# Kernel optimization log

Measured on AMD Instinct MI355X. Metric: run time of the kernel, lower is better.

## Reference

```python
import math
import jax, jax.numpy as jnp
from jax import lax

D_MODEL = 1024
BATCH = 4
SEQ = 4096
DEPTH = 4

EPS = 1e-6
N_BRANCH = 4
Q_BLOCK = 128

A_PATTERNS = ((128, 1), (512, 4), (2048, 16))
A_GROUPS = len(A_PATTERNS)
A_SLOTS = 6
A_HEAD_DIM = 64
A_HEADS = A_GROUPS * A_SLOTS
A_QKV = A_HEADS * A_HEAD_DIM
A_WIDTH = A_SLOTS * A_HEAD_DIM

B_WIDTH = 384
B_BLOCKS = 6
B_BLOCK_DIM = B_WIDTH // B_BLOCKS
B_CONV = 4
B_CONV_LEFT = 1
B_C = 8.0

C_HEADS = 4
C_HALF = 64
C_VDIM = 2 * C_HALF
C_QK = C_HEADS * 2 * C_HALF
C_WIDTH = C_HEADS * C_VDIM

D_HEADS = 6
D_NOPE = 64
D_ROPE = 32
D_VDIM = 64
D_QLR = 256
D_KVLR = 128
D_WIDTH = D_HEADS * D_VDIM
ROPE_BASE = 10000.0

IN_SPLITS = (
    ("a_q", A_QKV), ("a_k", A_QKV), ("a_v", A_QKV), ("a_g", A_WIDTH),
    ("b_x", B_WIDTH), ("b_g", B_WIDTH),
    ("c_q", C_QK), ("c_k", C_QK), ("c_v", C_WIDTH), ("c_g", C_WIDTH),
    ("d_cq", D_QLR), ("d_ckv", D_KVLR), ("d_kr", D_ROPE), ("d_g", D_WIDTH),
    ("gate", N_BRANCH * D_MODEL),
)
IN_WIDTH = sum(size for _, size in IN_SPLITS)


def rmsnorm(x, g):
    xf = x.astype(jnp.float32)
    y = xf * lax.rsqrt(jnp.mean(xf * xf, axis=-1, keepdims=True) + EPS)
    return (y * g.astype(jnp.float32)).astype(x.dtype)


def alibi_slopes(n):
    return jnp.asarray([2.0 ** (-8.0 * (i + 1) / n) for i in range(n)], dtype=jnp.float32)


def rope_tables(s):
    inv = ROPE_BASE ** (-jnp.arange(0, D_ROPE, 2, dtype=jnp.float32) / D_ROPE)
    ang = jnp.arange(s, dtype=jnp.float32)[:, None] * inv[None, :]
    return jnp.cos(ang), jnp.sin(ang)


def apply_rope(x, cos, sin):
    x1, x2 = jnp.split(x, 2, axis=-1)
    return jnp.concatenate([x1 * cos - x2 * sin, x1 * sin + x2 * cos], axis=-1)


def split_in(p):
    out, off = {}, 0
    for name, size in IN_SPLITS:
        out[name] = p[..., off:off + size]
        off += size
    return out


def dilated_window_attention(q, k, v, window, dilation, slopes):
    b, s, h, dh = q.shape
    n = window // (2 * dilation)
    L = s // dilation
    nb = -(-L // n)
    Lp = nb * n

    def to_sub(t):
        t = t.reshape(b, L, dilation, h, dh).transpose(0, 2, 3, 1, 4)
        return jnp.pad(t, ((0, 0), (0, 0), (0, 0), (0, Lp - L), (0, 0)))

    def neighbourhood(t):
        t = jnp.pad(to_sub(t), ((0, 0), (0, 0), (0, 0), (n, n), (0, 0)))
        t = t.reshape(b, dilation, h, nb + 2, n, dh)
        return jnp.concatenate([t[:, :, :, :-2], t[:, :, :, 1:-1], t[:, :, :, 2:]], axis=4)

    qs = to_sub(q).reshape(b, dilation, h, nb, n, dh)
    ks, vs = neighbourhood(k), neighbourhood(v)
    qi = jnp.arange(nb)[:, None] * n + jnp.arange(n)[None, :]
    ki = jnp.arange(nb)[:, None] * n - n + jnp.arange(3 * n)[None, :]
    rel = jnp.abs(ki[:, None, :] - qi[:, :, None])
    valid = (rel <= n) & (ki[:, None, :] >= 0) & (ki[:, None, :] < L)
    dist = (rel * dilation).astype(jnp.float32)
    sc = jnp.einsum("brhnqd,brhnkd->brhnqk", qs, ks) * (dh ** -0.5)
    sc = sc - slopes[:, None, None, None] * dist
    sc = jnp.where(valid, sc, -jnp.inf)
    lse = jax.nn.logsumexp(sc, axis=-1)
    o = jnp.einsum("brhnqk,brhnkd->brhnqd", jnp.exp(sc - lse[..., None]), vs)
    o = o.reshape(b, dilation, h, Lp, dh)[:, :, :, :L].transpose(0, 3, 1, 2, 4).reshape(b, s, h, dh)
    lse = lse.reshape(b, dilation, h, Lp)[..., :L].transpose(0, 3, 1, 2).reshape(b, s, h)
    return o, lse


def mixer_a(q, k, v):
    b, s, _ = q.shape
    shp = (b, s, A_GROUPS, A_SLOTS, A_HEAD_DIM)
    q, k, v = q.reshape(shp), k.reshape(shp), v.reshape(shp)
    slopes = alibi_slopes(A_SLOTS)
    outs, lses = [], []
    for g, (window, dilation) in enumerate(A_PATTERNS):
        o, l = dilated_window_attention(q[:, :, g], k[:, :, g], v[:, :, g], window, dilation, slopes)
        outs.append(o)
        lses.append(l)
    wts = jax.nn.softmax(jnp.stack(lses, axis=2), axis=2)
    o = jnp.einsum("bsgh,bsghd->bshd", wts, jnp.stack(outs, axis=2))
    return o.reshape(b, s, A_WIDTH)


def rglru_scan(xc, w_r, b_r, w_i, b_i, lam, reverse):
    b, s, w = xc.shape
    xb = xc.reshape(b, s, B_BLOCKS, B_BLOCK_DIM)
    r = jax.nn.sigmoid(jnp.einsum("bsnc,ncd->bsnd", xb, w_r).reshape(b, s, w) + b_r)
    i = jax.nn.sigmoid(jnp.einsum("bsnc,ncd->bsnd", xb, w_i).reshape(b, s, w) + b_i)
    log_a = -B_C * r * jax.nn.softplus(-lam.astype(jnp.float32))
    a = jnp.exp(log_a)
    u = jnp.sqrt(-jnp.expm1(2.0 * log_a)) * (i * xc)

    def combine(e1, e2):
        a1, u1 = e1
        a2, u2 = e2
        return a1 * a2, a2 * u1 + u2

    _, hseq = lax.associative_scan(combine, (a, u), reverse=reverse, axis=1)
    return hseq


def mixer_b(xb, conv_w, conv_b, w_r, b_r, w_i, b_i, lam):
    s = xb.shape[1]
    xp = jnp.pad(xb, ((0, 0), (B_CONV_LEFT, B_CONV - 1 - B_CONV_LEFT), (0, 0)))
    xc = conv_b + sum(xp[:, j:j + s] * conv_w[j] for j in range(B_CONV))
    h_fwd = rglru_scan(xc, w_r[0], b_r[0], w_i[0], b_i[0], lam[0], reverse=False)
    h_bwd = rglru_scan(xc, w_r[1], b_r[1], w_i[1], b_i[1], lam[1], reverse=True)
    return h_fwd + h_bwd


def mixer_c(q, k, v, lam_q1, lam_k1, lam_q2, lam_k2, subln, layer):
    b, s, _ = q.shape
    nq = s // Q_BLOCK
    q = q.reshape(b, nq, Q_BLOCK, C_HEADS, 2, C_HALF).transpose(1, 0, 2, 3, 4, 5)
    k = k.reshape(b, s, C_HEADS, 2, C_HALF)
    v = v.reshape(b, s, C_HEADS, C_VDIM)
    lam_init = 0.8 - 0.6 * math.exp(-0.3 * layer)
    lam = jnp.exp(jnp.sum(lam_q1 * lam_k1)) - jnp.exp(jnp.sum(lam_q2 * lam_k2)) + lam_init
    slopes = alibi_slopes(C_HEADS)
    pos = jnp.arange(s, dtype=jnp.float32)
    qpos = pos.reshape(nq, Q_BLOCK)

    def block(args):
        qb, qp = args
        sc = jnp.einsum("bqhcd,bkhcd->bhcqk", qb, k) * (C_HALF ** -0.5)
        sc = sc - slopes[None, :, None, None, None] * jnp.abs(qp[:, None] - pos[None, :])
        p = jax.nn.softmax(sc, axis=-1)
        return jnp.einsum("bhqk,bkhd->bqhd", p[:, :, 0] - lam * p[:, :, 1], v)

    o = lax.map(block, (q, qpos))
    o = o.transpose(1, 0, 2, 3, 4).reshape(b, s, C_HEADS, C_VDIM)
    o = rmsnorm(o, subln) * (1.0 - lam_init)
    return o.reshape(b, s, C_WIDTH)


def mixer_d(c_q, c_kv, k_rope, q_norm, kv_norm, w_uq, w_ukv, cos, sin):
    b, s, _ = c_q.shape
    nq = s // Q_BLOCK
    q = jnp.einsum("bsr,re->bse", rmsnorm(c_q, q_norm), w_uq).reshape(b, s, D_HEADS, D_NOPE + D_ROPE)
    kv = jnp.einsum("bsr,re->bse", rmsnorm(c_kv, kv_norm), w_ukv).reshape(b, s, D_HEADS, D_NOPE + D_VDIM)
    q_rope = apply_rope(q[..., D_NOPE:], cos[None, :, None], sin[None, :, None])
    k_nope, v = kv[..., :D_NOPE], kv[..., D_NOPE:]
    k_rope = apply_rope(k_rope, cos[None], sin[None])
    scale = (D_NOPE + D_ROPE) ** -0.5
    qn = q[..., :D_NOPE].reshape(b, nq, Q_BLOCK, D_HEADS, D_NOPE).transpose(1, 0, 2, 3, 4)
    qr = q_rope.reshape(b, nq, Q_BLOCK, D_HEADS, D_ROPE).transpose(1, 0, 2, 3, 4)

    def block(args):
        qnb, qrb = args
        sc = (jnp.einsum("bqhd,bkhd->bhqk", qnb, k_nope)
              + jnp.einsum("bqhr,bkr->bhqk", qrb, k_rope)) * scale
        p = jax.nn.softmax(sc, axis=-1)
        return jnp.einsum("bhqk,bkhd->bqhd", p, v)

    o = lax.map(block, (qn, qr))
    return o.transpose(1, 0, 2, 3, 4).reshape(b, s, D_WIDTH)


def setup_inputs(seed: int = 0) -> dict:
    key = jax.random.key(seed)
    ks = jax.random.split(key, 28)
    f32 = jnp.float32

    def nrm(k, shape, scale):
        return jax.random.normal(k, shape, f32) * scale

    def gain(k, shape):
        return 1.0 + 0.02 * jax.random.normal(k, shape, f32)

    a0 = jax.random.uniform(ks[11], (DEPTH, 2, B_WIDTH), f32, 0.9, 0.999)
    return {
        "x": nrm(ks[0], (BATCH, SEQ, D_MODEL), 1.0),
        "norm_pre": gain(ks[1], (DEPTH, D_MODEL)),
        "norm_post": gain(ks[2], (DEPTH, D_MODEL)),
        "w_in": nrm(ks[3], (DEPTH, D_MODEL, IN_WIDTH), D_MODEL ** -0.5),
        "conv_w": nrm(ks[4], (DEPTH, B_CONV, B_WIDTH), B_CONV ** -0.5),
        "conv_b": nrm(ks[5], (DEPTH, B_WIDTH), 0.01),
        "lru_wr": nrm(ks[6], (DEPTH, 2, B_BLOCKS, B_BLOCK_DIM, B_BLOCK_DIM), B_BLOCK_DIM ** -0.5),
        "lru_br": nrm(ks[7], (DEPTH, 2, B_WIDTH), 0.01),
        "lru_wi": nrm(ks[8], (DEPTH, 2, B_BLOCKS, B_BLOCK_DIM, B_BLOCK_DIM), B_BLOCK_DIM ** -0.5),
        "lru_bi": nrm(ks[9], (DEPTH, 2, B_WIDTH), 0.01),
        "lru_lambda": jnp.log(a0) - jnp.log1p(-a0),
        "diff_lam_q1": nrm(ks[12], (DEPTH, C_HALF), 0.1),
        "diff_lam_k1": nrm(ks[13], (DEPTH, C_HALF), 0.1),
        "diff_lam_q2": nrm(ks[14], (DEPTH, C_HALF), 0.1),
        "diff_lam_k2": nrm(ks[15], (DEPTH, C_HALF), 0.1),
        "diff_subln": gain(ks[16], (DEPTH, C_VDIM)),
        "mla_q_norm": gain(ks[17], (DEPTH, D_QLR)),
        "mla_kv_norm": gain(ks[18], (DEPTH, D_KVLR)),
        "mla_w_uq": nrm(ks[19], (DEPTH, D_QLR, D_HEADS * (D_NOPE + D_ROPE)), D_QLR ** -0.5),
        "mla_w_ukv": nrm(ks[20], (DEPTH, D_KVLR, D_HEADS * (D_NOPE + D_VDIM)), D_KVLR ** -0.5),
        "w_br_a": nrm(ks[21], (DEPTH, A_WIDTH, D_MODEL), A_WIDTH ** -0.5),
        "w_br_b": nrm(ks[22], (DEPTH, B_WIDTH, D_MODEL), B_WIDTH ** -0.5),
        "w_br_c": nrm(ks[23], (DEPTH, C_WIDTH, D_MODEL), C_WIDTH ** -0.5),
        "w_br_d": nrm(ks[24], (DEPTH, D_WIDTH, D_MODEL), D_WIDTH ** -0.5),
        "b_gate": nrm(ks[25], (DEPTH, N_BRANCH, D_MODEL), 0.01),
        "w_out": nrm(ks[26], (DEPTH, D_MODEL, D_MODEL), D_MODEL ** -0.5),
    }


def reference(x, norm_pre, norm_post, w_in, conv_w, conv_b, lru_wr, lru_br, lru_wi, lru_bi,
              lru_lambda, diff_lam_q1, diff_lam_k1, diff_lam_q2, diff_lam_k2, diff_subln,
              mla_q_norm, mla_kv_norm, mla_w_uq, mla_w_ukv, w_br_a, w_br_b, w_br_c, w_br_d,
              b_gate, w_out):
    b, s, _ = x.shape
    cos, sin = rope_tables(s)
    for l in range(DEPTH):
        h = rmsnorm(x, norm_pre[l])
        p = split_in(jnp.einsum("bsd,de->bse", h, w_in[l], preferred_element_type=jnp.float32))
        y_a = mixer_a(p["a_q"], p["a_k"], p["a_v"]) * jax.nn.silu(p["a_g"])
# ... rest of the reference not shown
```

## Files before the change

kernel.hip:

```cpp
#include <hip/hip_runtime.h>
#include <hip/hip_cooperative_groups.h>
#include <cstdio>
#include <cmath>
namespace cg = cooperative_groups;

#ifndef IM
#define IM 127
#endif
#ifndef ONE_LAUNCH
#define ONE_LAUNCH 1
#endif

typedef unsigned short u16;
typedef short bf16x8 __attribute__((ext_vector_type(8)));
typedef short s16x4 __attribute__((ext_vector_type(4)));
typedef float f32x4 __attribute__((ext_vector_type(4)));
typedef float f32x16 __attribute__((ext_vector_type(16)));
typedef unsigned u32x4 __attribute__((ext_vector_type(4)));
#define DI __device__ __forceinline__
#define LDSP(T, p) ((__attribute__((address_space(3))) T*)(p))

constexpr int NTOK = 16384, SEQ = 4096, DM = 1024, INW = 11552, DEPTH = 4;
constexpr int C_AQ = 0, C_AK = 1152, C_AV = 2304, C_AG = 3456, C_BX = 3840, C_BG = 4224, C_CQ = 4608, C_CK = 5120,
              C_CV = 5632, C_CG = 6144, C_DCQ = 6656, C_DCKV = 6912, C_DKR = 7040, C_DG = 7072, C_GATE = 7456;
constexpr int YW = 1664, Y_A = 0, Y_B = 384, Y_C = 768, Y_D = 1280;
constexpr float EPS = 1e-6f;
constexpr int NPHASE = 2 + 6 * DEPTH;

constexpr size_t OFF_CTR = 0;
constexpr size_t OFF_WINT = 4096;
constexpr size_t SZ_WINT = (size_t)DEPTH * 11776 * 1024 * 2;
constexpr size_t OFF_WUQT = OFF_WINT + SZ_WINT;
constexpr size_t SZ_WUQT = (size_t)DEPTH * 768 * 256 * 2;
constexpr size_t OFF_WUKVT = OFF_WUQT + SZ_WUQT;
constexpr size_t SZ_WUKVT = (size_t)DEPTH * 768 * 128 * 2;
constexpr size_t OFF_WBRT = OFF_WUKVT + SZ_WUKVT;
constexpr size_t SZ_WBRT = (size_t)DEPTH * 1024 * YW * 2;
constexpr size_t OFF_WOUTT = OFF_WBRT + SZ_WBRT;
constexpr size_t SZ_WOUTT = (size_t)DEPTH * 1024 * 1024 * 2;
constexpr size_t OFF_LRUT = OFF_WOUTT + SZ_WOUTT;
constexpr size_t SZ_LRUT = (size_t)DEPTH * 2 * 2 * 6 * 64 * 64 * 2;
constexpr size_t OFF_ROPE = OFF_LRUT + SZ_LRUT;
constexpr size_t SZ_ROPE = (size_t)SEQ * 16 * 2 * 4;
constexpr size_t OFF_HB = OFF_ROPE + SZ_ROPE;
constexpr size_t SZ_HB = (size_t)NTOK * DM * 2;
constexpr size_t OFF_P = OFF_HB + SZ_HB;
constexpr size_t SZ_P = (size_t)NTOK * INW * 2;
constexpr size_t OFF_DQ = OFF_P + SZ_P;
constexpr size_t SZ_DQ = (size_t)NTOK * 576 * 2;
constexpr size_t OFF_DK = OFF_DQ + SZ_DQ;
constexpr size_t OFF_DV = OFF_DK + SZ_DQ;
constexpr size_t SZ_DV = (size_t)NTOK * 384 * 2;
constexpr size_t OFF_AO = OFF_DV + SZ_DV;
constexpr size_t SZ_AO = (size_t)3 * NTOK * 384 * 2;
constexpr size_t OFF_ALSE = OFF_AO + SZ_AO;
constexpr size_t SZ_ALSE = (size_t)3 * NTOK * 6 * 4;
constexpr size_t OFF_SA = OFF_ALSE + SZ_ALSE;
constexpr size_t SZ_SA = (size_t)4 * 64 * 2 * 384 * 4;
constexpr size_t OFF_SU = OFF_SA + SZ_SA;
// ... 34 lines not shown
                      const float* __restrict__ kscale, float cmul) {
  float(*tile)[65] = (float(*)[65])shm;
  const int ntn = (N + 63) / 64, ntk = K / 64, nt = ntn * ntk, tid = threadIdx.x;
  for (int t = blockIdx.x; t < nt; t += gridDim.x) {
    const int tk = t % ntk, tn = t / ntk, k0 = tk * 64, n0 = tn * 64;
#pragma unroll
    for (int i = 0; i < 8; ++i) {
      const int k = (tid >> 6) + 8 * i, n = n0 + (tid & 63);
      float v = (n < N) ? src[(size_t)(k0 + k) * N + n] : 0.f;
      if (kscale) v *= kscale[k0 + k];
      tile[k][tid & 63] = v * cmul;
    }
    __syncthreads();
    {
      const int n = tid >> 3, kc = (tid & 7) * 8;
      if (n0 + n < N) {
        uint4 o;
        o.x = pack2(tile[kc + 0][n], tile[kc + 1][n]);
        o.y = pack2(tile[kc + 2][n], tile[kc + 3][n]);
        o.z = pack2(tile[kc + 4][n], tile[kc + 5][n]);
        o.w = pack2(tile[kc + 6][n], tile[kc + 7][n]);
        *(uint4*)(dst + (size_t)(n0 + n) * ldd + koff + k0 + kc) = o;
      }
    }
    __syncthreads();
  }
}

DI void phase_prologue(const Params& P) {
  char* ws = P.ws;
  for (int l = 0; l < DEPTH; ++l) {
    transpose_job(P.w_in + (size_t)l * DM * INW, DM, INW, (u16*)(ws + OFF_WINT) + (size_t)l * 11776 * 1024, 1024, 0, nullptr, 1.f);
    transpose_job(P.w_uq + (size_t)l * 256 * 576, 256, 576, (u16*)(ws + OFF_WUQT) + (size_t)l * 768 * 256, 256, 0,
                  P.qnorm + l * 256, 0.10206207261596575f  );
    transpose_job(P.w_ukv + (size_t)l * 128 * 768, 128, 768, (u16*)(ws + OFF_WUKVT) + (size_t)l * 768 * 128, 128, 0,
                  P.kvnorm + l * 128, 1.f);
    u16* wbr = (u16*)(ws + OFF_WBRT) + (size_t)l * 1024 * YW;
    transpose_job(P.w_br_a + (size_t)l * 384 * DM, 384, DM, wbr, YW, Y_A, nullptr, 1.f);
    transpose_job(P.w_br_b + (size_t)l * 384 * DM, 384, DM, wbr, YW, Y_B, nullptr, 1.f);
    transpose_job(P.w_br_c + (size_t)l * 512 * DM, 512, DM, wbr, YW, Y_C, nullptr, 1.f);
    transpose_job(P.w_br_d + (size_t)l * 384 * DM, 384, DM, wbr, YW, Y_D, nullptr, 1.f);
    transpose_job(P.w_out + (size_t)l * DM * DM, DM, DM, (u16*)(ws + OFF_WOUTT) + (size_t)l * DM * DM, DM, 0, nullptr, 1.f);
  }
  const int gtid = blockIdx.x * 512 + threadIdx.x, gn = gridDim.x * 512;
  u16* lruT = (u16*)(ws + OFF_LRUT);
  for (int idx = gtid; idx < DEPTH * 2 * 2 * 6 * 4096; idx += gn) {
    const int c = idx & 63, d = (idx >> 6) & 63, n = (idx >> 12) % 6, ri = ((idx >> 12) / 6) & 1, ld = (idx >> 12) / 12;
    const float* w = ri ? P.lru_wi : P.lru_wr;
    lruT[idx] = f2bf(w[((size_t)(ld * 6 + n) * 64 + c) * 64 + d]);
  }
  float* rope = (float*)(ws + OFF_ROPE);
  for (int idx = gtid; idx < SEQ * 16; idx += gn) {
    const int pos = idx >> 4, i = idx & 15;
    double f = (double)pos * P.inv[i] * 0.15915494309189533577;
    f -= rint(f);
    rope[idx * 2] = __builtin_amdgcn_cosf((float)f);
    rope[idx * 2 + 1] = __builtin_amdgcn_sinf((float)f);
  }
}

DI float wave_sum(float v) {
#pragma unroll
  for (int o = 32; o > 0; o >>= 1) v += __shfl_xor(v, o);
  return v;
}
DI void phase_norm(const Params& P, int l) {
  const int lane = threadIdx.x & 63, gw = blockIdx.x * 8 + (threadIdx.x >> 6), nw = gridDim.x * 8;
// ... 58 lines not shown
  constexpr int TILE_A = 32768, TILE_B = NF * 8192, STAGE_B = TILE_A + TILE_B;
  const int tid = otid(), wid = tid >> 6, lane = tid & 63, wr = wid >> 2, wc = wid & 3, fr = lane & 15, fq = lane >> 4;
  int sR[4], sC[4];
#pragma unroll
  for (int i = 0; i < 4; ++i) stage_rc2(wid * 1024 + i * 8192 + lane * 16, sR[i], sC[i]);
#define SA_(b) (shm + (b) * STAGE_B)
#define SB_(b) (shm + (b) * STAGE_B + TILE_A)
#define GSTAGE(buf, kt)                                                                                              \
  do {                                                                                                               \
    _Pragma("unroll") for (int i = 0; i < 4; ++i)                                                                    \
      __builtin_amdgcn_global_load_lds((const unsigned*)(A + (size_t)sR[i] * lda + (kt) * 64 + sC[i]),              \
                                       LDSP(unsigned, SA_(buf) + wid * 1024 + i * 8192), 16, 0, 0);                  \
    _Pragma("unroll") for (int i = 0; i < NF; ++i)                                                                   \
      __builtin_amdgcn_global_load_lds((const unsigned*)(Bt + (size_t)sR[i] * ldb + (kt) * 64 + sC[i]),             \
                                       LDSP(unsigned, SB_(buf) + wid * 1024 + i * 8192), 16, 0, 0);                  \
  } while (0)
  GSTAGE(0, 0);
  WAIT_V0();
  __syncthreads();
#pragma unroll 1
  for (int t = 0; t < nt; ++t) {
    const int cur = t & 1;
    if (t + 1 < nt) GSTAGE(cur ^ 1, t + 1);
#pragma unroll
    for (int ks = 0; ks < 2; ++ks) {
      bf16x8 At[8], Bf[NF];
#pragma unroll
      for (int m = 0; m < 8; ++m) At[m] = *(const bf16x8*)(SA_(cur) + lds_byte2(wr * 128 + m * 16 + fr, ks * 32 + fq * 8));
#pragma unroll
      for (int n = 0; n < NF; ++n) Bf[n] = *(const bf16x8*)(SB_(cur) + lds_byte2(wc * 16 * NF + n * 16 + fr, ks * 32 + fq * 8));
#pragma unroll
      for (int m = 0; m < 8; ++m)
#pragma unroll
        for (int n = 0; n < NF; ++n) acc[m][n] = MFMA16(At[m], Bf[n], acc[m][n]);
      __builtin_amdgcn_sched_barrier(0);
    }
    WAIT_V0();
    __syncthreads();
  }
#undef SA_
#undef SB_
#undef GSTAGE
}

DI void tile_remap(int t, int nM, int nN, int& pm, int& pn) {
  const int nwg = nM * nN;
  int q = nwg / 8, r = nwg % 8, xcd = t % 8, off = t / 8;
  int w = (xcd < r ? xcd * (q + 1) : r * (q + 1) + (xcd - r) * q) + off;
  int nig = 8 * nN, gid = w / nig, fm = gid * 8, gsz = min(nM - fm, 8);
  pm = fm + ((w % nig) % gsz);
  pn = (w % nig) / gsz;
}

DI void phase_inproj(const Params& P, int l) {
  const u16* hb = (const u16*)(P.ws + OFF_HB);
  const u16* wT = (const u16*)(P.ws + OFF_WINT) + (size_t)l * 11776 * 1024;
  u16* p = (u16*)(P.ws + OFF_P);
  const int tid = otid(), wid = tid >> 6, lane = tid & 63, wr = wid >> 2, wc = wid & 3, fr = lane & 15, fq = lane >> 4;
  const int nM = 64, nN = 46;
  for (int t = blockIdx.x; t < nM * nN; t += gridDim.x) {
    int pm, pn;
    tile_remap(t, nM, nN, pm, pn);
    f32x4 acc[8][4];
#pragma unroll
    for (int m = 0; m < 8; ++m)
#pragma unroll
      for (int n = 0; n < 4; ++n) acc[m][n] = f32x4{0.f, 0.f, 0.f, 0.f};
    gemm_tile<4>(hb + (size_t)pm * 256 * DM, DM, wT + (size_t)pn * 256 * DM, DM, DM / 64, acc);
#pragma unroll
    for (int n = 0; n < 4; ++n) {
      const int col0 = pn * 256 + wc * 64 + n * 16;
      if (col0 >= INW) continue;
      const int col = col0 + fr;
      int kind = 0;
      if (col0 < C_AK) kind = 1;
      else if (col0 >= C_CQ && col0 < C_CK) kind = 1;
      else if ((col0 >= C_AG && col0 < C_BX) || (col0 >= C_BG && col0 < C_CQ) || (col0 >= C_CG && col0 < C_DCQ) ||
               (col0 >= C_DG && col0 < C_GATE)) kind = 2;
      else if (col0 >= C_GATE) kind = 3;
      float bg = 0.f;
      if (kind == 3) bg = P.b_gate[l * 4096 + col - C_GATE];
#pragma unroll
      for (int m = 0; m < 8; ++m) {
#pragma unroll
        for (int j = 0; j < 4; ++j) {
          const int row = pm * 256 + wr * 128 + m * 16 + fq * 4 + j;
          float v = acc[m][n][j];
          if (kind == 1) v *= 0.125f;
          else if (kind == 2) v = siluf_(v);
          else if (kind == 3) v = sigmoidf_(v + bg);
          p[(size_t)row * INW + col] = f2bf(v);
        }
      }
    }
  }
}

template <int DQK, int DV, typename BiasF>
DI void flash_tile(const bf16x8 (&qf)[DQK / 16], const char* Kt, int KP, const char* Vt, int VP, f32x16 (&o)[DV / 32],
                   float& m, float& lsum, BiasF bias) {
  const int lane = otid() & 63, r = lane & 31, h = lane >> 5;
  f32x16 s[2];
#pragma unroll
  for (int sub = 0; sub < 2; ++sub) {
#pragma unroll
    for (int i = 0; i < 16; ++i) s[sub][i] = 0.f;
#pragma unroll
    for (int ks = 0; ks < DQK / 16; ++ks) {
      const bf16x8 kf = *(const bf16x8*)(Kt + (sub * 32 + r) * KP + ks * 32 + h * 16);
      s[sub] = MFMA32(kf, qf[ks], s[sub]);
    }
  }
  float tmax = -INFINITY;
#pragma unroll
  for (int sub = 0; sub < 2; ++sub)
#pragma unroll
    for (int i = 0; i < 16; ++i) {
      const float v = bias(sub * 32 + crow(i, h), s[sub][i]);
      s[sub][i] = v;
      tmax = fmaxf(tmax, v);
    }
  tmax = fmaxf(tmax, __shfl_xor(tmax, 32));
  const float m_new = fmaxf(m, tmax);
  const float m_safe = (m_new == -INFINITY) ? 0.f : m_new;
  const float alpha = __expf(m - m_safe);
  float psum = 0.f;
#pragma unroll
  for (int sub = 0; sub < 2; ++sub)
#pragma unroll
    for (int i = 0; i < 16; ++i) {
      const float pv = __expf(s[sub][i] - m_safe);
      s[sub][i] = pv;
      psum += pv;
    }
  psum += __shfl_xor(psum, 32);
  lsum = lsum * alpha + psum;
  m = m_new;
#pragma unroll
  for (int mt = 0; mt < DV / 32; ++mt)
#pragma unroll
    for (int i = 0; i < 16; ++i) o[mt][i] *= alpha;
  const int i16 = lane & 15, q4 = i16 >> 2, p4 = i16 & 3, blk = (lane >> 4) & 1;
#pragma unroll
  for (int kk = 0; kk < 4; ++kk) {
    const int sub = kk >> 1, s2 = kk & 1;
    u32x4 pu;
#pragma unroll
    for (int jj = 0; jj < 4; ++jj) pu[jj] = pack2(s[sub][8 * s2 + 2 * jj], s[sub][8 * s2 + 2 * jj + 1]);
    const bf16x8 pfv = __builtin_bit_cast(bf16x8, pu);
#pragma unroll
    for (int mt = 0; mt < DV / 32; ++mt) {
      const char* vb = Vt + (kk * 16 + 4 * h + q4) * VP + (mt * 32 + 16 * blk + 4 * p4) * 2;
      const s16x4 lo = __builtin_amdgcn_ds_read_tr16_b64_v4i16(LDSP(s16x4, vb));
      const s16x4 hi = __builtin_amdgcn_ds_read_tr16_b64_v4i16(LDSP(s16x4, vb + 8 * VP));
      const bf16x8 vf = __builtin_shufflevector(lo, hi, 0, 1, 2, 3, 4, 5, 6, 7);
      o[mt] = MFMA32(vf, pfv, o[mt]);
    }
  }
}

DI void a_attn_item(const Params& P, int item) {
  const u16* p = (const u16*)(P.ws + OFF_P);
  u16* Ao = (u16*)(P.ws + OFF_AO);
  float* Alse = (float*)(P.ws + OFF_ALSE);
  const int tid = otid(), lane = tid & 63, w = tid >> 6, r32 = lane & 31, h = lane >> 5;
  const int u = item * 8 + w;
  const int half = u & 1, nbr = (u >> 1) & 63, hi = u >> 7, slot = hi % 6, g = (hi / 6) % 3, b = hi / 18;
  const int dil = (g == 0) ? 1 : (g == 1 ? 4 : 16);
  const int L = SEQ / dil, res = nbr % dil, l0 = (nbr / dil) * 64;
  const float slope = exp2f(-8.f * (float)(slot + 1) / 6.f) * (float)dil;
  const int lq = l0 + half * 32 + r32;
  const size_t qrow = (size_t)b * SEQ + res + dil * lq;
  bf16x8 qf[4];
#pragma unroll
  for (int ks = 0; ks < 4; ++ks) qf[ks] = *(const bf16x8*)(p + qrow * INW + C_AQ + g * 384 + slot * 64 + ks * 16 + h * 8);
  char* Kw = shm + w * 18432;
  char* Vw = Kw + 9216;
  f32x16 o[2];
#pragma unroll
  for (int mt = 0; mt < 2; ++mt)
#pragma unroll
    for (int i = 0; i < 16; ++i) o[mt][i] = 0.f;
  float m = -INFINITY, lsum = 0.f;
  for (int kt = 0; kt < 3; ++kt) {
    const int lk0 = l0 - 64 + kt * 64;
    uint4 kv[8], vv[8];
#pragma unroll
    for (int i = 0; i < 8; ++i) {
      const int idx = lane + 64 * i, rr = idx >> 3, ch = idx & 7, lk = lk0 + rr;
      const bool valid = (lk >= 0) && (lk < L);
      const size_t krow = (size_t)b * SEQ + res + dil * (valid ? lk : 0);
      const u16* src = p + krow * INW + g * 384 + slot * 64 + ch * 8;
      kv[i] = valid ? *(const uint4*)(src + C_AK) : uint4{0, 0, 0, 0};
      vv[i] = valid ? *(const uint4*)(src + C_AV) : uint4{0, 0, 0, 0};
    }
    __builtin_amdgcn_wave_barrier();
#pragma unroll
    for (int i = 0; i < 8; ++i) {
      const int idx = lane + 64 * i, rr = idx >> 3, ch = idx & 7;
      *(uint4*)(Kw + rr * 144 + ch * 16) = kv[i];
      *(uint4*)(Vw + rr * 144 + ch * 16) = vv[i];
    }
    __builtin_amdgcn_wave_barrier();
    flash_tile<64, 64>(qf, Kw, 144, Vw, 144, o, m, lsum, [&](int key, float v) {
      const int lk = lk0 + key, rel = lk - lq, ar = rel < 0 ? -rel : rel;
      const bool ok = (ar <= 64) && (lk >= 0) && (lk < L);
      return ok ? v - slope * (float)ar : -INFINITY;
    });
    __builtin_amdgcn_wave_barrier();
  }
  const float inv = 1.f / lsum;
#pragma unroll
  for (int mt = 0; mt < 2; ++mt)
#pragma unroll
    for (int g4 = 0; g4 < 4; ++g4) {
      uint2 ov;
      ov.x = pack2(o[mt][4 * g4] * inv, o[mt][4 * g4 + 1] * inv);
      ov.y = pack2(o[mt][4 * g4 + 2] * inv, o[mt][4 * g4 + 3] * inv);
      *(uint2*)(Ao + ((size_t)g * NTOK + qrow) * 384 + slot * 64 + mt * 32 + 8 * g4 + 4 * h) = ov;
    }
  if (h == 0) Alse[((size_t)g * NTOK + qrow) * 6 + slot] = m + __logf(lsum);
}

DI void a_combine_item(const Params& P, int item) {
  const u16* p = (const u16*)(P.ws + OFF_P);
  const u16* Ao = (const u16*)(P.ws + OFF_AO);
  const float* Alse = (const float*)(P.ws + OFF_ALSE);
  u16* Y = (u16*)(P.ws + OFF_Y);
  for (int idx = otid(); idx < 128 * 48; idx += 512) {
    const size_t tok = (size_t)item * 128 + idx / 48;
    const int sc = idx % 48, slot = sc >> 3, d0 = (sc & 7) * 8;
    const float l0 = Alse[(0 * (size_t)NTOK + tok) * 6 + slot], l1 = Alse[(1 * (size_t)NTOK + tok) * 6 + slot],
                l2 = Alse[(2 * (size_t)NTOK + tok) * 6 + slot];
    const float mx = fmaxf(l0, fmaxf(l1, l2));
    float w0 = __expf(l0 - mx), w1 = __expf(l1 - mx), w2 = __expf(l2 - mx);
    const float ws_ = 1.f / (w0 + w1 + w2);
    w0 *= ws_; w1 *= ws_; w2 *= ws_;
    const uint4 a0 = *(const uint4*)(Ao + (0 * (size_t)NTOK + tok) * 384 + slot * 64 + d0);
    const uint4 a1 = *(const uint4*)(Ao + (1 * (size_t)NTOK + tok) * 384 + slot * 64 + d0);
    const uint4 a2 = *(const uint4*)(Ao + (2 * (size_t)NTOK + tok) * 384 + slot * 64 + d0);
    const uint4 gg = *(const uint4*)(p + tok * INW + C_AG + slot * 64 + d0);
    const unsigned* pa0 = (const unsigned*)&a0; const unsigned* pa1 = (const unsigned*)&a1; const unsigned* pa2 = (const unsigned*)&a2;
    const unsigned* pg = (const unsigned*)&gg;
    unsigned ov[4];
#pragma unroll
    for (int j = 0; j < 4; ++j) {
      const float lo = (w0 * bf2f(pa0[j] & 0xffff) + w1 * bf2f(pa1[j] & 0xffff) + w2 * bf2f(pa2[j] & 0xffff)) * bf2f(pg[j] & 0xffff);
      const float hi = (w0 * bf2f(pa0[j] >> 16) + w1 * bf2f(pa1[j] >> 16) + w2 * bf2f(pa2[j] >> 16)) * bf2f(pg[j] >> 16);
      ov[j] = pack2(lo, hi);
    }
    *(uint4*)(Y + tok * YW + Y_A + slot * 64 + d0) = uint4{ov[0], ov[1], ov[2], ov[3]};
  }
}

DI void b_item(const Params& P, int l, int item, int mode) {
  const u16* p = (const u16*)(P.ws + OFF_P);
  float* sA = (float*)(P.ws + OFF_SA);
  float* sU = (float*)(P.ws + OFF_SU);
  u16* Y = (u16*)(P.ws + OFF_Y);
  const u16* lruT = (const u16*)(P.ws + OFF_LRUT);
  const int tid = otid(), lane = tid & 63, w = tid >> 6;
  const int n = item % 6, ck = (item / 6) & 63, b = item / 384;
  const int t0 = ck * 64;
  float(*xs)[64] = (float(*)[64])(shm);
  float(*xcf)[64] = (float(*)[64])(shm + 17408);
  u16(*xcb)[72] = (u16(*)[72])(shm + 33792);
  float(*gt)[64][64] = (float(*)[64][64])(shm + 43008);
  float(*hs)[64][64] = (float(*)[64][64])(shm + 108544);
// ... 112 lines not shown
  float* rsq = (float*)(shm + 131072);
  {
    const int row = tid >> 1, hf = tid & 1;
    const u16* src = A + (size_t)row * INW + hf * (K / 2);
    float ss = 0.f;
    for (int c = 0; c < K / 2; c += 8) {
      const uint4 v = *(const uint4*)(src + c);
      const unsigned* pv = (const unsigned*)&v;
#pragma unroll
      for (int j = 0; j < 4; ++j) {
        const float a = bf2f(pv[j] & 0xffff), bq = bf2f(pv[j] >> 16);
        ss += a * a + bq * bq;
      }
    }
    ss += __shfl_xor(ss, 1);
    if (!hf) rsq[row] = rsqrtf(ss / (float)K + EPS);
  }
  __syncthreads();
  f32x4 acc[8][4];
#pragma unroll
  for (int m = 0; m < 8; ++m)
#pragma unroll
    for (int n = 0; n < 4; ++n) acc[m][n] = f32x4{0.f, 0.f, 0.f, 0.f};
  gemm_tile<4>(A, INW, Bt, K, K / 64, acc);
  if (isq) {
#pragma unroll
    for (int n = 0; n < 4; ++n) {
      const int col0 = pn * 256 + wc * 64 + n * 16;
      if (col0 >= 576) continue;
      const int hh = col0 / 96, e0 = col0 % 96;
      if (e0 == 80) continue;
#pragma unroll
      for (int m = 0; m < 8; ++m) {
        __builtin_amdgcn_sched_barrier(0);
#pragma unroll
        for (int j = 0; j < 4; ++j) {
          const int rl = wr * 128 + m * 16 + fq * 4 + j;
          const size_t row = (size_t)pm * 256 + rl;
          const float rs = rsq[rl];
          const float v = acc[m][n][j] * rs;
          if (e0 == 64) {
            const float x2 = acc[m][(n + 1) & 3][j] * rs;
            const int pos = (int)(row & (SEQ - 1));
            const float c = rope[(pos * 16 + fr) * 2], s = rope[(pos * 16 + fr) * 2 + 1];
            Dq[row * 576 + hh * 96 + 64 + fr] = f2bf(v * c - x2 * s);
            Dq[row * 576 + hh * 96 + 80 + fr] = f2bf(v * s + x2 * c);
          } else {
            Dq[row * 576 + hh * 96 + e0 + fr] = f2bf(v);
          }
        }
      }
    }
  } else {
#pragma unroll
    for (int n = 0; n < 4; ++n) {
      const int col0 = pn * 256 + wc * 64 + n * 16;
      const int hh = col0 / 128, e0 = col0 % 128;
#pragma unroll
      for (int m = 0; m < 8; ++m) {
        __builtin_amdgcn_sched_barrier(0);
#pragma unroll
        for (int j = 0; j < 4; ++j) {
          const int rl = wr * 128 + m * 16 + fq * 4 + j;
          const size_t row = (size_t)pm * 256 + rl;
          const float v = acc[m][n][j] * rsq[rl];
          if (e0 < 64) Dk[row * 576 + hh * 96 + e0 + fr] = f2bf(v);
          else Dv[row * 384 + hh * 64 + (e0 - 64) + fr] = f2bf(v);
        }
      }
    }
    if (pn == 0) {
      for (int idx = tid; idx < 256 * 16; idx += 512) {
        const int rl = idx >> 4, i = idx & 15;
        const size_t row = (size_t)pm * 256 + rl;
        const float x1 = bf2f(p[row * INW + C_DKR + i]), x2 = bf2f(p[row * INW + C_DKR + 16 + i]);
        const int pos = (int)(row & (SEQ - 1));
        const float c = rope[(pos * 16 + i) * 2], s = rope[(pos * 16 + i) * 2 + 1];
        const u16 o1 = f2bf(x1 * c - x2 * s), o2 = f2bf(x1 * s + x2 * c);
#pragma unroll
        for (int hh = 0; hh < 6; ++hh) {
          Dk[row * 576 + hh * 96 + 64 + i] = o1;
          Dk[row * 576 + hh * 96 + 80 + i] = o2;
        }
      }
    }
  }
}

DI void c_attn_item(const Params& P, int l, int item) {
  const u16* p = (const u16*)(P.ws + OFF_P);
  u16* Y = (u16*)(P.ws + OFF_Y);
  const int tid = otid(), lane = tid & 63, w = tid >> 6, r32 = lane & 31, h = lane >> 5;
  const int qb = item & 31, hh = (item >> 5) & 3, b = item >> 7;
  const int cmap = w >> 2, q0 = qb * 128 + (w & 3) * 32;
  const size_t qrow = (size_t)b * SEQ + q0 + r32;
  const float slope = exp2f(-2.f * (float)(hh + 1));
  bf16x8 qf[4];
#pragma unroll
  for (int ks = 0; ks < 4; ++ks) qf[ks] = *(const bf16x8*)(p + qrow * INW + C_CQ + hh * 128 + cmap * 64 + ks * 16 + h * 8);
  constexpr int KP = 272, STG = 2 * 64 * KP;
  f32x16 o[4];
#pragma unroll
  for (int mt = 0; mt < 4; ++mt)
#pragma unroll
    for (int i = 0; i < 16; ++i) o[mt][i] = 0.f;
  float m = -INFINITY, lsum = 0.f;
  const u16* kvbase = p + (size_t)b * SEQ * INW + hh * 128;
  uint4 st0, st1, st2, st3;
  const int crr = tid >> 4, cch = tid & 15;
#define gload(kt)                                                                                       \
  do {                                                                                                  \
    const u16* g0 = kvbase + (size_t)((kt) * 64 + crr) * INW + cch * 8;                                 \
    st0 = *(const uint4*)(g0 + C_CK);                                                                   \
    st1 = *(const uint4*)(g0 + (size_t)32 * INW + C_CK);                                                \
    st2 = *(const uint4*)(g0 + C_CV);                                                                   \
    st3 = *(const uint4*)(g0 + (size_t)32 * INW + C_CV);                                                \
  } while (0)
#define lstore(buf)                                                                                     \
  do {                                                                                                  \
    char* l0 = shm + (buf) * STG + crr * KP + cch * 16;                                                 \
    *(uint4*)(l0) = st0;                                                                                \
    *(uint4*)(l0 + 32 * KP) = st1;                                                                      \
    *(uint4*)(l0 + 64 * KP) = st2;                                                                      \
    *(uint4*)(l0 + 96 * KP) = st3;                                                                      \
  } while (0)
  gload(0);
  lstore(0);
  __syncthreads();
  const float qpos = (float)(q0 + r32);
// ... 92 lines not shown
  } while (0)
#define lstore(buf)                                                   \
  do {                                                                \
    *(uint4*)(shm + (buf) * STG + lo0) = st0;                         \
    *(uint4*)(shm + (buf) * STG + lo1) = st1;                         \
    if (has2) *(uint4*)(shm + (buf) * STG + lo2) = st2;               \
  } while (0)
  gload(0);
  lstore(0);
  __syncthreads();
  for (int kt = 0; kt < 64; ++kt) {
    const int cur = kt & 1;
    if (kt + 1 < 64) gload(kt + 1);
    flash_tile<96, 64>(qf, shm + cur * STG, KP, shm + cur * STG + 64 * KP, VP, o, m, lsum, [&](int, float v) { return v; });
    if (kt + 1 < 64) lstore(cur ^ 1);
    __syncthreads();
  }
#undef gload
#undef lstore
  const float inv = 1.f / lsum;
#pragma unroll
  for (int mt = 0; mt < 2; ++mt)
#pragma unroll
    for (int g4 = 0; g4 < 4; ++g4) {
      const int dv0 = mt * 32 + 8 * g4 + 4 * h;
      const uint2 gg = *(const uint2*)(p + qrow * INW + C_DG + hh * 64 + dv0);
      uint2 ov;
      ov.x = pack2(o[mt][4 * g4] * inv * bf2f(gg.x & 0xffff), o[mt][4 * g4 + 1] * inv * bf2f(gg.x >> 16));
      ov.y = pack2(o[mt][4 * g4 + 2] * inv * bf2f(gg.y & 0xffff), o[mt][4 * g4 + 3] * inv * bf2f(gg.y >> 16));
      *(uint2*)(Y + qrow * YW + Y_D + hh * 64 + dv0) = ov;
    }
}

DI void phase_prep(const Params& P, int l) {
  unsigned* ctr = (unsigned*)(P.ws + OFF_CTR) + (l * 2 + 0);
  constexpr int N_D = 384, N_B = 1536, N_A = 1152;
  for (;;) {
    const int item = next_item(ctr);
    if (item >= N_D + N_B + N_A) break;
    if (item < 192) { if (IM & 1) dprep_item<true>(P, l, item); }
    else if (item < N_D) { if (IM & 1) dprep_item<false>(P, l, item - 192); }
    else if (item < N_D + N_B) { if (IM & 2) b_item(P, l, item - N_D, 0); }
    else { if (IM & 4) a_attn_item(P, item - N_D - N_B); }
  }
}
DI void phase_attn(const Params& P, int l) {
  unsigned* ctr = (unsigned*)(P.ws + OFF_CTR) + (l * 2 + 1);
  constexpr int N_C = 512, N_D = 384, N_B = 1536, N_A = 128;
  for (;;) {
    const int item = next_item(ctr);
    if (item >= N_C + N_D + N_B + N_A) break;
    if (item < N_C) { if (IM & 8) c_attn_item(P, l, item); }
    else if (item < N_C + N_D) { if (IM & 16) d_attn_item(P, item - N_C); }
    else if (item < N_C + N_D + N_B) { if (IM & 32) b_item(P, l, item - N_C - N_D, 1); }
    else { if (IM & 64) a_combine_item(P, item - N_C - N_D - N_B); }
  }
}

DI void phase_merge(const Params& P, int l) {
  const u16* p = (const u16*)(P.ws + OFF_P);
  const u16* Y = (const u16*)(P.ws + OFF_Y);
  const u16* wT = (const u16*)(P.ws + OFF_WBRT) + (size_t)l * 1024 * YW;
  u16* mrg = (u16*)(P.ws + OFF_HB);
  const int tid = otid(), wid = tid >> 6, lane = tid & 63, wr = wid >> 2, wc = wid & 3, fr = lane & 15, fq = lane >> 4;
  for (int t = blockIdx.x; t < 64 * 8; t += gridDim.x) {
    const int pn = t & 7, pm = t >> 3;
    f32x4 mg[8][2];
#pragma unroll
    for (int m = 0; m < 8; ++m)
#pragma unroll
      for (int n = 0; n < 2; ++n) mg[m][n] = f32x4{0.f, 0.f, 0.f, 0.f};
#pragma unroll 1
    for (int br = 0; br < 4; ++br) {
      const int koff = (br == 0) ? Y_A : (br == 1 ? Y_B : (br == 2 ? Y_C : Y_D));
      const int nk = (br == 2) ? 8 : 6;
      f32x4 acc[8][2];
#pragma unroll
      for (int m = 0; m < 8; ++m)
#pragma unroll
        for (int n = 0; n < 2; ++n) acc[m][n] = f32x4{0.f, 0.f, 0.f, 0.f};
      gemm_tile<2>(Y + (size_t)pm * 256 * YW + koff, YW, wT + (size_t)pn * 128 * YW + koff, YW, nk, acc);
#pragma unroll
      for (int m = 0; m < 8; ++m)
#pragma unroll
        for (int n = 0; n < 2; ++n)
#pragma unroll
          for (int j = 0; j < 4; ++j) {
            const size_t row = (size_t)pm * 256 + wr * 128 + m * 16 + fq * 4 + j;
            const int col = pn * 128 + wc * 32 + n * 16 + fr;
            const float g = bf2f(p[row * INW + C_GATE + br * 1024 + col]);
            mg[m][n][j] += g * acc[m][n][j];
          }
    }
#pragma unroll
    for (int m = 0; m < 8; ++m)
#pragma unroll
      for (int n = 0; n < 2; ++n)
#pragma unroll
        for (int j = 0; j < 4; ++j) {
          const size_t row = (size_t)pm * 256 + wr * 128 + m * 16 + fq * 4 + j;
          const int col = pn * 128 + wc * 32 + n * 16 + fr;
          mrg[row * DM + col] = f2bf(mg[m][n][j]);
        }
  }
}

DI void phase_outproj(const Params& P, int l) {
  const u16* mrg = (const u16*)(P.ws + OFF_HB);
  const u16* wT = (const u16*)(P.ws + OFF_WOUTT) + (size_t)l * DM * DM;
  float* oraw = (float*)(P.ws + OFF_P);
  const int tid = otid(), wid = tid >> 6, lane = tid & 63, wr = wid >> 2, wc = wid & 3, fr = lane & 15, fq = lane >> 4;
  for (int t = blockIdx.x; t < 64 * 4; t += gridDim.x) {
    const int pn = t & 3, pm = t >> 2;
    f32x4 acc[8][4];
#pragma unroll
    for (int m = 0; m < 8; ++m)
#pragma unroll
      for (int n = 0; n < 4; ++n) acc[m][n] = f32x4{0.f, 0.f, 0.f, 0.f};
    gemm_tile<4>(mrg + (size_t)pm * 256 * DM, DM, wT + (size_t)pn * 256 * DM, DM, DM / 64, acc);
#pragma unroll
    for (int m = 0; m < 8; ++m)
#pragma unroll
      for (int n = 0; n < 4; ++n)
#pragma unroll
        for (int j = 0; j < 4; ++j) {
          const size_t row = (size_t)pm * 256 + wr * 128 + m * 16 + fq * 4 + j;
          const int col = pn * 256 + wc * 64 + n * 16 + fr;
          oraw[row * DM + col] = acc[m][n][j];
        }
  }
}

__global__ void __launch_bounds__(512, 2) mixer_megakernel(Params P) {
  cg::grid_group grid = cg::this_grid();
  for (int ph = P.phase_lo; ph < P.phase_hi; ++ph) {
    if (ph > P.phase_lo) grid.sync();
#ifndef ONLY
#define ONLY -1
#endif
    if (ph == 0) { if (ONLY<0||ONLY==0) phase_prologue(P); continue; }
    if (ph == NPHASE - 1) { if (ONLY<0||ONLY==1) phase_norm(P, DEPTH); continue; }
    const int l = (ph - 1) / 6, s = (ph - 1) % 6;
    switch (s) {
      case 0: if (ONLY<0||ONLY==1) phase_norm(P, l); break;
      case 1: if (ONLY<0||ONLY==2) phase_inproj(P, l); break;
      case 2: if (ONLY<0||ONLY==3) phase_prep(P, l); break;
      case 3: if (ONLY<0||ONLY==4) phase_attn(P, l); break;
      case 4: if (ONLY<0||ONLY==5) phase_merge(P, l); break;
      default: if (ONLY<0||ONLY==6) phase_outproj(P, l); break;
    }
  }
}

extern "C" void kernel_launch(void* const* d_in, const int* in_sizes, int n_in, void* d_out, int out_size, void* d_ws,
                              size_t ws_size, hipStream_t stream) {
  (void)in_sizes; (void)n_in; (void)out_size;
  if (ws_size < WS_NEED) { fprintf(stderr, "workspace too small: %zu < %zu\n", ws_size, WS_NEED); return; }
  Params P{};
  const float** f = (const float**)&P;
  for (int i = 0; i < 26; ++i) f[i] = (const float*)d_in[i];
  P.out = (float*)d_out;
  P.ws = (char*)d_ws;
  for (int i = 0; i < 16; ++i) P.inv[i] = std::pow(10000.0, -(double)i / 16.0);
  hipMemsetAsync(d_ws, 0, 4096, stream);
#if ONE_LAUNCH
  static int grid_blocks = 0;
  if (!grid_blocks) {
    int dev = 0, cus = 0, per_cu = 0;
    hipGetDevice(&dev);
    hipDeviceGetAttribute(&cus, hipDeviceAttributeMultiprocessorCount, dev);
    hipOccupancyMaxActiveBlocksPerMultiprocessor(&per_cu, mixer_megakernel, 512, 0);
    if (per_cu < 1) per_cu = 1;
    grid_blocks = cus * per_cu;
  }
  P.phase_lo = 0;
// ... 13 lines not shown
```

Before: 8.770 ms.

## Transpose GEMM MFMA operands for row-contiguous vector stores and use exp2 softmax

Swaps the MFMA operand order so each lane holds four consecutive columns of one output row. The in-projection, MLA prep, merge and out-projection epilogues can then write packed 8- or 16-byte vectors instead of scattered 2-byte scalar stores, which is meant to cut global store transactions. Softmax work moves to the base-2 domain: log2e is folded into the query scales, ALiBi slopes and the MLA q weight. It also uses exp2 and log2, replaces cross-half shuffles with permlane32 swaps, and skips output rescaling when no lane's alpha changed. A REP debug path for repeating phases is added under an ifdef.

```diff
diff --git a/kernel.hip b/kernel.hip
--- a/kernel.hip
+++ b/kernel.hip
@@ -25,6 +25,7 @@
               C_CV = 5632, C_CG = 6144, C_DCQ = 6656, C_DCKV = 6912, C_DKR = 7040, C_DG = 7072, C_GATE = 7456;
 constexpr int YW = 1664, Y_A = 0, Y_B = 384, Y_C = 768, Y_D = 1280;
 constexpr float EPS = 1e-6f;
+constexpr float LOG2E = 1.4426950408889634f, QSC = 0.125f * 1.4426950408889634f;
 constexpr int NPHASE = 2 + 6 * DEPTH;
 
 constexpr size_t OFF_CTR = 0;
@@ -125,7 +126,7 @@
   for (int l = 0; l < DEPTH; ++l) {
     transpose_job(P.w_in + (size_t)l * DM * INW, DM, INW, (u16*)(ws + OFF_WINT) + (size_t)l * 11776 * 1024, 1024, 0, nullptr, 1.f);
     transpose_job(P.w_uq + (size_t)l * 256 * 576, 256, 576, (u16*)(ws + OFF_WUQT) + (size_t)l * 768 * 256, 256, 0,
-                  P.qnorm + l * 256, 0.10206207261596575f  );
+                  P.qnorm + l * 256, 0.10206207261596575f * LOG2E  );
     transpose_job(P.w_ukv + (size_t)l * 128 * 768, 128, 768, (u16*)(ws + OFF_WUKVT) + (size_t)l * 768 * 128, 128, 0,
                   P.kvnorm + l * 128, 1.f);
     u16* wbr = (u16*)(ws + OFF_WBRT) + (size_t)l * 1024 * YW;
@@ -250,7 +251,7 @@
 #pragma unroll
       for (int m = 0; m < 8; ++m)
 #pragma unroll
-        for (int n = 0; n < NF; ++n) acc[m][n] = MFMA16(At[m], Bf[n], acc[m][n]);
+        for (int n = 0; n < NF; ++n) acc[m][n] = MFMA16(Bf[n], At[m], acc[m][n]);
       __builtin_amdgcn_sched_barrier(0);
     }
     WAIT_V0();
@@ -289,31 +290,35 @@
     for (int n = 0; n < 4; ++n) {
       const int col0 = pn * 256 + wc * 64 + n * 16;
       if (col0 >= INW) continue;
-      const int col = col0 + fr;
       int kind = 0;
       if (col0 < C_AK) kind = 1;
       else if (col0 >= C_CQ && col0 < C_CK) kind = 1;
       else if ((col0 >= C_AG && col0 < C_BX) || (col0 >= C_BG && col0 < C_CQ) || (col0 >= C_CG && col0 < C_DCQ) ||
                (col0 >= C_DG && col0 < C_GATE)) kind = 2;
       else if (col0 >= C_GATE) kind = 3;
-      float bg = 0.f;
-      if (kind == 3) bg = P.b_gate[l * 4096 + col - C_GATE];
+      float4 bg = float4{0.f, 0.f, 0.f, 0.f};
+      if (kind == 3) bg = *(const float4*)(P.b_gate + l * 4096 + col0 - C_GATE + fq * 4);
 #pragma unroll
       for (int m = 0; m < 8; ++m) {
-#pragma unroll
-        for (int j = 0; j < 4; ++j) {
-          const int row = pm * 256 + wr * 128 + m * 16 + fq * 4 + j;
-          float v = acc[m][n][j];
-          if (kind == 1) v *= 0.125f;
-          else if (kind == 2) v = siluf_(v);
-          else if (kind == 3) v = sigmoidf_(v + bg);
-          p[(size_t)row * INW + col] = f2bf(v);
-        }
-      }
-    }
-  }
-}
-
+        const size_t row = (size_t)pm * 256 + wr * 128 + m * 16 + fr;
+        float v0 = acc[m][n][0], v1 = acc[m][n][1], v2 = acc[m][n][2], v3 = acc[m][n][3];
+        if (kind == 1) { v0 *= QSC; v1 *= QSC; v2 *= QSC; v3 *= QSC; }
+        else if (kind == 2) { v0 = siluf_(v0); v1 = siluf_(v1); v2 = siluf_(v2); v3 = siluf_(v3); }
+        else if (kind == 3) { v0 = sigmoidf_(v0 + bg.x); v1 = sigmoidf_(v1 + bg.y); v2 = sigmoidf_(v2 + bg.z); v3 = sigmoidf_(v3 + bg.w); }
+        *(uint2*)(p + row * INW + col0 + fq * 4) = uint2{pack2(v0, v1), pack2(v2, v3)};
+      }
+    }
+  }
+}
+
+DI float half_max(float x) {
+  auto r = __builtin_amdgcn_permlane32_swap(__float_as_uint(x), __float_as_uint(x), false, false);
+  return fmaxf(__uint_as_float(r[0]), __uint_as_float(r[1]));
+}
+DI float half_sum(float x) {
+  auto r = __builtin_amdgcn_permlane32_swap(__float_as_uint(x), __float_as_uint(x), false, false);
+  return __uint_as_float(r[0]) + __uint_as_float(r[1]);
+}
 template <int DQK, int DV, typename BiasF>
 DI void flash_tile(const bf16x8 (&qf)[DQK / 16], const char* Kt, int KP, const char* Vt, int VP, f32x16 (&o)[DV / 32],
                    float& m, float& lsum, BiasF bias) {
@@ -338,26 +343,28 @@
       s[sub][i] = v;
       tmax = fmaxf(tmax, v);
     }
-  tmax = fmaxf(tmax, __shfl_xor(tmax, 32));
+  tmax = half_max(tmax);
   const float m_new = fmaxf(m, tmax);
   const float m_safe = (m_new == -INFINITY) ? 0.f : m_new;
-  const float alpha = __expf(m - m_safe);
+  const float alpha = __builtin_amdgcn_exp2f(m - m_safe);
   float psum = 0.f;
 #pragma unroll
   for (int sub = 0; sub < 2; ++sub)
 #pragma unroll
     for (int i = 0; i < 16; ++i) {
-      const float pv = __expf(s[sub][i] - m_safe);
+      const float pv = __builtin_amdgcn_exp2f(s[sub][i] - m_safe);
       s[sub][i] = pv;
       psum += pv;
     }
-  psum += __shfl_xor(psum, 32);
+  psum = half_sum(psum);
   lsum = lsum * alpha + psum;
   m = m_new;
-#pragma unroll
-  for (int mt = 0; mt < DV / 32; ++mt)
-#pragma unroll
-    for (int i = 0; i < 16; ++i) o[mt][i] *= alpha;
+  if (__builtin_amdgcn_ballot_w64(alpha != 1.f) != 0) {
+#pragma unroll
+    for (int mt = 0; mt < DV / 32; ++mt)
+#pragma unroll
+      for (int i = 0; i < 16; ++i) o[mt][i] *= alpha;
+  }
   const int i16 = lane & 15, q4 = i16 >> 2, p4 = i16 & 3, blk = (lane >> 4) & 1;
 #pragma unroll
   for (int kk = 0; kk < 4; ++kk) {
@@ -386,7 +393,7 @@
   const int half = u & 1, nbr = (u >> 1) & 63, hi = u >> 7, slot = hi % 6, g = (hi / 6) % 3, b = hi / 18;
   const int dil = (g == 0) ? 1 : (g == 1 ? 4 : 16);
   const int L = SEQ / dil, res = nbr % dil, l0 = (nbr / dil) * 64;
-  const float slope = exp2f(-8.f * (float)(slot + 1) / 6.f) * (float)dil;
+  const float slope = exp2f(-8.f * (float)(slot + 1) / 6.f) * (float)dil * LOG2E;
   const int lq = l0 + half * 32 + r32;
   const size_t qrow = (size_t)b * SEQ + res + dil * lq;
   bf16x8 qf[4];
@@ -437,7 +444,7 @@
       ov.y = pack2(o[mt][4 * g4 + 2] * inv, o[mt][4 * g4 + 3] * inv);
       *(uint2*)(Ao + ((size_t)g * NTOK + qrow) * 384 + slot * 64 + mt * 32 + 8 * g4 + 4 * h) = ov;
     }
-  if (h == 0) Alse[((size_t)g * NTOK + qrow) * 6 + slot] = m + __logf(lsum);
+  if (h == 0) Alse[((size_t)g * NTOK + qrow) * 6 + slot] = m + __log2f(lsum);
 }
 
 DI void a_combine_item(const Params& P, int item) {
@@ -451,7 +458,7 @@
     const float l0 = Alse[(0 * (size_t)NTOK + tok) * 6 + slot], l1 = Alse[(1 * (size_t)NTOK + tok) * 6 + slot],
                 l2 = Alse[(2 * (size_t)NTOK + tok) * 6 + slot];
     const float mx = fmaxf(l0, fmaxf(l1, l2));
-    float w0 = __expf(l0 - mx), w1 = __expf(l1 - mx), w2 = __expf(l2 - mx);
+    float w0 = exp2f(l0 - mx), w1 = exp2f(l1 - mx), w2 = exp2f(l2 - mx);
     const float ws_ = 1.f / (w0 + w1 + w2);
     w0 *= ws_; w1 *= ws_; w2 *= ws_;
     const uint4 a0 = *(const uint4*)(Ao + (0 * (size_t)NTOK + tok) * 384 + slot * 64 + d0);
@@ -630,22 +637,22 @@
       if (e0 == 80) continue;
 #pragma unroll
       for (int m = 0; m < 8; ++m) {
-        __builtin_amdgcn_sched_barrier(0);
-#pragma unroll
-        for (int j = 0; j < 4; ++j) {
-          const int rl = wr * 128 + m * 16 + fq * 4 + j;
-          const size_t row = (size_t)pm * 256 + rl;
-          const float rs = rsq[rl];
-          const float v = acc[m][n][j] * rs;
-          if (e0 == 64) {
-            const float x2 = acc[m][(n + 1) & 3][j] * rs;
-            const int pos = (int)(row & (SEQ - 1));
-            const float c = rope[(pos * 16 + fr) * 2], s = rope[(pos * 16 + fr) * 2 + 1];
-            Dq[row * 576 + hh * 96 + 64 + fr] = f2bf(v * c - x2 * s);
-            Dq[row * 576 + hh * 96 + 80 + fr] = f2bf(v * s + x2 * c);
-          } else {
-            Dq[row * 576 + hh * 96 + e0 + fr] = f2bf(v);
-          }
+        const int rl = wr * 128 + m * 16 + fr;
+        const size_t row = (size_t)pm * 256 + rl;
+        const float rs = rsq[rl];
+        const float v0 = acc[m][n][0] * rs, v1 = acc[m][n][1] * rs, v2 = acc[m][n][2] * rs, v3 = acc[m][n][3] * rs;
+        if (e0 == 64) {
+          const float x0 = acc[m][(n + 1) & 3][0] * rs, x1 = acc[m][(n + 1) & 3][1] * rs, x2 = acc[m][(n + 1) & 3][2] * rs,
+                      x3 = acc[m][(n + 1) & 3][3] * rs;
+          const int pos = (int)(row & (SEQ - 1));
+          const float4 ca = *(const float4*)(rope + (pos * 16 + fq * 4) * 2);
+          const float4 cb = *(const float4*)(rope + (pos * 16 + fq * 4) * 2 + 4);
+          *(uint2*)(Dq + row * 576 + hh * 96 + 64 + fq * 4) =
+              uint2{pack2(v0 * ca.x - x0 * ca.y, v1 * ca.z - x1 * ca.w), pack2(v2 * cb.x - x2 * cb.y, v3 * cb.z - x3 * cb.w)};
+          *(uint2*)(Dq + row * 576 + hh * 96 + 80 + fq * 4) =
+              uint2{pack2(v0 * ca.y + x0 * ca.x, v1 * ca.w + x1 * ca.z), pack2(v2 * cb.y + x2 * cb.x, v3 * cb.w + x3 * cb.z)};
+        } else {
+          *(uint2*)(Dq + row * 576 + hh * 96 + e0 + fq * 4) = uint2{pack2(v0, v1), pack2(v2, v3)};
         }
       }
     }
@@ -656,15 +663,12 @@
       const int hh = col0 / 128, e0 = col0 % 128;
 #pragma unroll
       for (int m = 0; m < 8; ++m) {
-        __builtin_amdgcn_sched_barrier(0);
-#pragma unroll
-        for (int j = 0; j < 4; ++j) {
-          const int rl = wr * 128 + m * 16 + fq * 4 + j;
-          const size_t row = (size_t)pm * 256 + rl;
-          const float v = acc[m][n][j] * rsq[rl];
-          if (e0 < 64) Dk[row * 576 + hh * 96 + e0 + fr] = f2bf(v);
-          else Dv[row * 384 + hh * 64 + (e0 - 64) + fr] = f2bf(v);
-        }
+        const int rl = wr * 128 + m * 16 + fr;
+        const size_t row = (size_t)pm * 256 + rl;
+        const float rs = rsq[rl];
+        const uint2 ov = uint2{pack2(acc[m][n][0] * rs, acc[m][n][1] * rs), pack2(acc[m][n][2] * rs, acc[m][n][3] * rs)};
+        if (e0 < 64) *(uint2*)(Dk + row * 576 + hh * 96 + e0 + fq * 4) = ov;
+        else *(uint2*)(Dv + row * 384 + hh * 64 + (e0 - 64) + fq * 4) = ov;
       }
     }
     if (pn == 0) {
@@ -692,7 +696,7 @@
   const int qb = item & 31, hh = (item >> 5) & 3, b = item >> 7;
   const int cmap = w >> 2, q0 = qb * 128 + (w & 3) * 32;
   const size_t qrow = (size_t)b * SEQ + q0 + r32;
-  const float slope = exp2f(-2.f * (float)(hh + 1));
+  const float slope = exp2f(-2.f * (float)(hh + 1)) * LOG2E;
   bf16x8 qf[4];
 #pragma unroll
   for (int ks = 0; ks < 4; ++ks) qf[ks] = *(const bf16x8*)(p + qrow * INW + C_CQ + hh * 128 + cmap * 64 + ks * 16 + h * 8);
@@ -851,8 +855,8 @@
     }
 }
 
-DI void phase_prep(const Params& P, int l) {
-  unsigned* ctr = (unsigned*)(P.ws + OFF_CTR) + (l * 2 + 0);
+DI void phase_prep(const Params& P, int l, int coff = 0) {
+  unsigned* ctr = (unsigned*)(P.ws + OFF_CTR) + (l * 2 + 0) + coff;
   constexpr int N_D = 384, N_B = 1536, N_A = 1152;
   for (;;) {
     const int item = next_item(ctr);
@@ -863,8 +867,8 @@
     else { if (IM & 4) a_attn_item(P, item - N_D - N_B); }
   }
 }
-DI void phase_attn(const Params& P, int l) {
-  unsigned* ctr = (unsigned*)(P.ws + OFF_CTR) + (l * 2 + 1);
+DI void phase_attn(const Params& P, int l, int coff = 0) {
+  unsigned* ctr = (unsigned*)(P.ws + OFF_CTR) + (l * 2 + 1) + coff;
   constexpr int N_C = 512, N_D = 384, N_B = 1536, N_A = 128;
   for (;;) {
     const int item = next_item(ctr);
@@ -902,25 +906,24 @@
 #pragma unroll
       for (int m = 0; m < 8; ++m)
 #pragma unroll
-        for (int n = 0; n < 2; ++n)
-#pragma unroll
-          for (int j = 0; j < 4; ++j) {
-            const size_t row = (size_t)pm * 256 + wr * 128 + m * 16 + fq * 4 + j;
-            const int col = pn * 128 + wc * 32 + n * 16 + fr;
-            const float g = bf2f(p[row * INW + C_GATE + br * 1024 + col]);
-            mg[m][n][j] += g * acc[m][n][j];
-          }
+        for (int n = 0; n < 2; ++n) {
+          const size_t row = (size_t)pm * 256 + wr * 128 + m * 16 + fr;
+          const int col = pn * 128 + wc * 32 + n * 16 + fq * 4;
+          const uint2 g = *(const uint2*)(p + row * INW + C_GATE + br * 1024 + col);
+          mg[m][n][0] += bf2f(g.x & 0xffff) * acc[m][n][0];
+          mg[m][n][1] += bf2f(g.x >> 16) * acc[m][n][1];
+          mg[m][n][2] += bf2f(g.y & 0xffff) * acc[m][n][2];
+          mg[m][n][3] += bf2f(g.y >> 16) * acc[m][n][3];
+        }
     }
 #pragma unroll
     for (int m = 0; m < 8; ++m)
 #pragma unroll
-      for (int n = 0; n < 2; ++n)
-#pragma unroll
-        for (int j = 0; j < 4; ++j) {
-          const size_t row = (size_t)pm * 256 + wr * 128 + m * 16 + fq * 4 + j;
-          const int col = pn * 128 + wc * 32 + n * 16 + fr;
-          mrg[row * DM + col] = f2bf(mg[m][n][j]);
-        }
+      for (int n = 0; n < 2; ++n) {
+        const size_t row = (size_t)pm * 256 + wr * 128 + m * 16 + fr;
+        const int col = pn * 128 + wc * 32 + n * 16 + fq * 4;
+        *(uint2*)(mrg + row * DM + col) = uint2{pack2(mg[m][n][0], mg[m][n][1]), pack2(mg[m][n][2], mg[m][n][3])};
+      }
   }
 }
 
@@ -941,11 +944,10 @@
     for (int m = 0; m < 8; ++m)
 #pragma unroll
       for (int n = 0; n < 4; ++n)
-#pragma unroll
-        for (int j = 0; j < 4; ++j) {
-          const size_t row = (size_t)pm * 256 + wr * 128 + m * 16 + fq * 4 + j;
-          const int col = pn * 256 + wc * 64 + n * 16 + fr;
-          oraw[row * DM + col] = acc[m][n][j];
+      {
+          const size_t row = (size_t)pm * 256 + wr * 128 + m * 16 + fr;
+          const int col = pn * 256 + wc * 64 + n * 16 + fq * 4;
+          *(float4*)(oraw + row * DM + col) = float4{acc[m][n][0], acc[m][n][1], acc[m][n][2], acc[m][n][3]};
         }
   }
 }
@@ -960,6 +962,18 @@
     if (ph == 0) { if (ONLY<0||ONLY==0) phase_prologue(P); continue; }
     if (ph == NPHASE - 1) { if (ONLY<0||ONLY==1) phase_norm(P, DEPTH); continue; }
     const int l = (ph - 1) / 6, s = (ph - 1) % 6;
+#ifdef REP
+    if (s == REP) {
+      switch (s) {
+        case 1: phase_inproj(P, l); break;
+        case 2: phase_prep(P, l, 16); break;
+        case 3: phase_attn(P, l, 16); break;
+        case 4: phase_merge(P, l); break;
+        case 5: phase_outproj(P, l); break;
+      }
+      grid.sync();
+    }
+#endif
     switch (s) {
       case 0: if (ONLY<0||ONLY==1) phase_norm(P, l); break;
       case 1: if (ONLY<0||ONLY==2) phase_inproj(P, l); break;
```

Result: faster. 8.381 ms (-4.4%).
